# Performance work log

Hardware: AMD Instinct MI355X
Metric: run time of the kernel (lower is better)

The kernel has to match this reference:

```python
"""Two layers of a bidirectional hybrid encoder trunk with Hymba-style parallel head groups.

Each layer: RMSNorm -> ONE combined input projection whose columns are partitioned among
three token mixers (multi-scale centred pooling, bidirectional order-2 Hyena long
convolution, chunked gMLP spatial gating) -> outputs concatenated over head groups ->
ONE output projection -> residual add; then RMSNorm -> gated MLP with a centred depthwise
conv (width 3) between up-projection and activation -> residual add. Final RMSNorm.

Input  x: (BATCH, SEQ, D_MODEL) float32
Output  : (BATCH, SEQ, D_MODEL)
"""
import math
import jax, jax.numpy as jnp
from jax import lax
import numpy as np

D_MODEL = 2048
BATCH = 2
SEQ = 4096
DEPTH = 2

D_MIX = D_MODEL
D_POOL = D_MIX // 4
D_HYENA = 3 * D_MIX // 8
D_GMLP = D_MIX - D_POOL - D_HYENA
POOL_WINDOWS = (2, 4, 8, 16)
N_POOL_GROUPS = len(POOL_WINDOWS)
POOL_GROUP_DIM = D_POOL // N_POOL_GROUPS
FILTER_BANDS = 16
FILTER_EMB = 1 + 2 * FILTER_BANDS
FILTER_HIDDEN = 64
DECAY_TARGET = 1e-2
FAST_DECAY_PCT = 0.3
SLOW_DECAY_PCT = 1.5
CHUNK = 128
GMLP_HEAD_DIM = 128
N_GMLP_HEADS = D_GMLP // GMLP_HEAD_DIM
D_IN_PROJ = D_POOL + 3 * D_HYENA + 2 * D_GMLP
D_FF = 5632
CONV_WIDTH = 3
RMS_EPS = 1e-6
LN_EPS = 1e-5


def rmsnorm(x, g):
    xf = x.astype(jnp.float32)
    y = xf * lax.rsqrt(jnp.mean(xf * xf, axis=-1, keepdims=True) + RMS_EPS)
    return (y * g.astype(jnp.float32)).astype(x.dtype)


def layernorm(x, g, b):
    xf = x.astype(jnp.float32)
    mu = jnp.mean(xf, axis=-1, keepdims=True)
    var = jnp.mean(jnp.square(xf - mu), axis=-1, keepdims=True)
    y = (xf - mu) * lax.rsqrt(var + LN_EPS)
    return (y * g.astype(jnp.float32) + b.astype(jnp.float32)).astype(x.dtype)


def dwconv3(x, w, b):
    """Centred depthwise conv over positions, width 3, zero padding. x (B,L,C), w (3,C), b (C)."""
    L = x.shape[1]
    xp = jnp.pad(x, ((0, 0), (1, 1), (0, 0)))
    return xp[:, :L] * w[0] + xp[:, 1:L + 1] * w[1] + xp[:, 2:] * w[2] + b


def multiscale_pool_mixer(xa, w_pool, b_pool, scale):
    """Mixer A. xa (B,L,D_POOL): 4 channel groups, centred mean over windows 2/4/8/16
    (cumulative-sum form, count excludes padding) minus token, per-group linear, per-channel scale."""
    B, L, _ = xa.shape
    xf = xa.reshape(B, L, N_POOL_GROUPS, POOL_GROUP_DIM).astype(jnp.float32)
    csum = jnp.concatenate([jnp.zeros_like(xf[:, :1]), jnp.cumsum(xf, axis=1)], axis=1)
    t = np.arange(L)
    pooled = []
    for g, w in enumerate(POOL_WINDOWS):
        lo = np.maximum(t - w // 2, 0)
        hi = np.minimum(t + w // 2 - 1, L - 1)
        cnt = (hi - lo + 1).astype(np.float32)
        s = csum[:, hi + 1, g] - csum[:, lo, g]
        pooled.append(s / cnt[None, :, None])
    pooled = jnp.stack(pooled, axis=2)
    diff = (pooled - xf).astype(xa.dtype)
    y = jnp.einsum('blgc,gcd->blgd', diff, w_pool) + b_pool
    return y.reshape(B, L, D_POOL) * scale


def filter_features(L):
    """Positions 0..L-1 -> (L, FILTER_EMB) features [t, cos, -sin] and t in [0,1] (L,1)."""
    t = jnp.linspace(0.0, 1.0, L, dtype=jnp.float32)[:, None]
    w = 2.0 * math.pi * jnp.arange(L, dtype=jnp.float32)[:, None] / L
    f = jnp.linspace(1e-4, FILTER_BANDS - 1, FILTER_BANDS, dtype=jnp.float32)[None, :]
    return jnp.concatenate([t, jnp.cos(f * w), -jnp.sin(f * w)], axis=-1), t


def implicit_filters(feat, t, w1, b1, fr1, w2, b2, fr2, w3):
    """Small sine-activated FFN over positional features times exponential-decay window.
    Returns forward-lag and backward-lag filters, each (L, D_HYENA), float32."""
    f32 = lambda a: a.astype(jnp.float32)
    h = jnp.sin(f32(fr1) * (feat @ f32(w1) + f32(b1)))
    h = jnp.sin(f32(fr2) * (h @ f32(w2) + f32(b2)))
    h = h @ f32(w3)
    deltas = jnp.linspace(math.log(DECAY_TARGET) / SLOW_DECAY_PCT,
                          math.log(DECAY_TARGET) / FAST_DECAY_PCT, D_HYENA, dtype=jnp.float32)
    decay = jnp.exp(-t * jnp.abs(deltas)[None, :])
    return h[:, :D_HYENA] * decay, h[:, D_HYENA:] * decay


def bidirectional_fftconv(z, h_fwd, h_bwd):
    """y[t] = sum_{s<=t} h_fwd[t-s] z[s] + sum_{s>t} h_bwd[s-t] z[s], via FFT of size 2L."""
    B, L, C = z.shape
    k = jnp.concatenate([h_fwd, jnp.zeros((1, C), h_fwd.dtype), h_bwd[:0:-1]], axis=0)
    k_f = jnp.fft.rfft(k, n=2 * L, axis=0)
    z_f = jnp.fft.rfft(z.astype(jnp.float32), n=2 * L, axis=1)
    return jnp.fft.irfft(z_f * k_f[None], n=2 * L, axis=1)[:, :L]


def hyena_mixer(xb, short_w, short_b, h_fwd, h_bwd, d_skip):
    """Mixer B (order 2): x0 * (h * (x1 * v) + D * (x1 * v)) with width-3 convolved projections."""
    xs = dwconv3(xb, short_w, short_b)
    x0, x1, v = jnp.split(xs, 3, axis=-1)
    z = x1 * v
    y = bidirectional_fftconv(z, h_fwd, h_bwd).astype(z.dtype) + d_skip * z
    return x0 * y


def chunked_spatial_gating(xc, ln_g, ln_b, w_s, b_s):
    """Mixer C: gelu -> split u,v -> LayerNorm(v) -> per-head 128x128 position mixing within
    chunks of 128 positions (full, bidirectional) plus bias -> u * gate."""
    B, L, _ = xc.shape
    z = jax.nn.gelu(xc)
    u, v = jnp.split(z, 2, axis=-1)
    v = layernorm(v, ln_g, ln_b).reshape(B, L // CHUNK, CHUNK, N_GMLP_HEADS, GMLP_HEAD_DIM)
    g = jnp.einsum('bnpec,eqp->bnqec', v, w_s) + b_s.T[:, :, None]
    return u * g.reshape(B, L, D_GMLP)


def setup_inputs(seed: int = 0) -> dict:
    key = jax.random.key(seed)
    ks = jax.random.split(key, 27)
    nrm = lambda k, shape, s: s * jax.random.normal(k, shape, jnp.float32)
    c = POOL_GROUP_DIM
    return {
        "x": nrm(ks[0], (BATCH, SEQ, D_MODEL), 1.0),
        "norm_mix": 1.0 + nrm(ks[1], (DEPTH, D_MODEL), 0.05),
        "w_in": nrm(ks[2], (DEPTH, D_MODEL, D_IN_PROJ), D_MODEL ** -0.5),
        "pool_w": nrm(ks[3], (DEPTH, N_POOL_GROUPS, c, c), c ** -0.5),
        "pool_b": nrm(ks[4], (DEPTH, N_POOL_GROUPS, c), 0.02),
        "pool_scale": 1.0 + nrm(ks[5], (DEPTH, D_POOL), 0.1),
        "hy_short_w": nrm(ks[6], (DEPTH, CONV_WIDTH, 3 * D_HYENA), 0.5),
        "hy_short_b": nrm(ks[7], (DEPTH, 3 * D_HYENA), 0.02),
        "hy_filt_w1": nrm(ks[8], (DEPTH, FILTER_EMB, FILTER_HIDDEN), FILTER_EMB ** -0.5),
        "hy_filt_b1": nrm(ks[9], (DEPTH, FILTER_HIDDEN), 0.5),
        "hy_filt_freq1": 1.0 + nrm(ks[10], (DEPTH, FILTER_HIDDEN), 0.1),
        "hy_filt_w2": nrm(ks[11], (DEPTH, FILTER_HIDDEN, FILTER_HIDDEN), FILTER_HIDDEN ** -0.5),
        "hy_filt_b2": nrm(ks[12], (DEPTH, FILTER_HIDDEN), 0.5),
        "hy_filt_freq2": 1.0 + nrm(ks[13], (DEPTH, FILTER_HIDDEN), 0.1),
        "hy_filt_w3": nrm(ks[14], (DEPTH, FILTER_HIDDEN, 2 * D_HYENA), 0.005),
        "hy_skip": nrm(ks[15], (DEPTH, D_HYENA), 0.5),
        "gm_ln_g": 1.0 + nrm(ks[16], (DEPTH, D_GMLP), 0.05),
        "gm_ln_b": nrm(ks[17], (DEPTH, D_GMLP), 0.02),
        "gm_w_s": nrm(ks[18], (DEPTH, N_GMLP_HEADS, CHUNK, CHUNK), CHUNK ** -0.5),
        "gm_b_s": 1.0 + nrm(ks[19], (DEPTH, N_GMLP_HEADS, CHUNK), 0.1),
        "w_out": nrm(ks[20], (DEPTH, D_MIX, D_MODEL), D_MIX ** -0.5),
        "norm_ffn": 1.0 + nrm(ks[21], (DEPTH, D_MODEL), 0.05),
        "ffn_w_up": nrm(ks[22], (DEPTH, D_MODEL, 2 * D_FF), D_MODEL ** -0.5),
        "ffn_conv_w": nrm(ks[23], (DEPTH, CONV_WIDTH, 2 * D_FF), 0.5),
        "ffn_conv_b": nrm(ks[24], (DEPTH, 2 * D_FF), 0.02),
        "ffn_w_down": nrm(ks[25], (DEPTH, D_FF, D_MODEL), D_FF ** -0.5),
        "norm_final": 1.0 + nrm(ks[26], (D_MODEL,), 0.05),
    }


def reference(x, norm_mix, w_in, pool_w, pool_b, pool_scale, hy_short_w, hy_short_b,
              hy_filt_w1, hy_filt_b1, hy_filt_freq1, hy_filt_w2, hy_filt_b2, hy_filt_freq2,
              hy_filt_w3, hy_skip, gm_ln_g, gm_ln_b, gm_w_s, gm_b_s, w_out, norm_ffn,
              ffn_w_up, ffn_conv_w, ffn_conv_b, ffn_w_down, norm_final):
    L = x.shape[1]
    feat, t = filter_features(L)
    a_end = D_POOL
    b_end = D_POOL + 3 * D_HYENA
    for i in range(DEPTH):
        h = rmsnorm(x, norm_mix[i])
        p = h @ w_in[i]
        y_a = multiscale_pool_mixer(p[..., :a_end], pool_w[i], pool_b[i], pool_scale[i])
        h_fwd, h_bwd = implicit_filters(feat, t, hy_filt_w1[i], hy_filt_b1[i], hy_filt_freq1[i],
                                        hy_filt_w2[i], hy_filt_b2[i], hy_filt_freq2[i], hy_filt_w3[i])
        y_b = hyena_mixer(p[..., a_end:b_end], hy_short_w[i], hy_short_b[i], h_fwd, h_bwd, hy_skip[i])
        y_c = chunked_spatial_gating(p[..., b_end:], gm_ln_g[i], gm_ln_b[i], gm_w_s[i], gm_b_s[i])
        x = x + jnp.concatenate([y_a, y_b, y_c], axis=-1) @ w_out[i]
        h = rmsnorm(x, norm_ffn[i])
        up = dwconv3(h @ ffn_w_up[i], ffn_conv_w[i], ffn_conv_b[i])
        gate, val = jnp.split(up, 2, axis=-1)
        x = x + (jax.nn.silu(gate) * val) @ ffn_w_down[i]
    return rmsnorm(x, norm_final)
```

## Files before the change

### kernel.hip

```cpp
#include <hip/hip_runtime.h>
#include <hip/hip_cooperative_groups.h>
#include <cstdio>
namespace cg = cooperative_groups;

#define LAS __attribute__((address_space(3)))
typedef unsigned short bf16_t;
typedef short bf16x8 __attribute__((ext_vector_type(8)));
typedef float f32x4 __attribute__((ext_vector_type(4)));
typedef unsigned u32x4 __attribute__((ext_vector_type(4)));
typedef unsigned u32x2 __attribute__((ext_vector_type(2)));

constexpr int D_MODEL = 2048, SEQ = 4096, NTOK = 8192, D_INP = 4352, D_FF = 5632, D_UP = 11264;
constexpr int D_HY = 768, D_GM = 768;
constexpr int COL_HY = 512, COL_GM = 2816;
constexpr int MIX_HY = 512, MIX_GM = 1280;

constexpr size_t SZ_WT_IN = (size_t)D_INP * D_MODEL * 2, SZ_WT_OUT = (size_t)D_MODEL * D_MODEL * 2, SZ_WT_UP = (size_t)D_UP * D_MODEL * 2, SZ_WT_DN = (size_t)D_MODEL * D_FF * 2;
constexpr size_t SZ_POOLWT = 4 * 128 * 128 * 2, SZ_KF = (size_t)768 * 8192 * 8, SZ_H2 = (size_t)4096 * 64 * 4, SZ_STATS = (size_t)NTOK * 12 * 2 * 4;
constexpr size_t OFF_WT_IN = 0;
constexpr size_t OFF_WT_OUT = OFF_WT_IN + 2 * SZ_WT_IN;
constexpr size_t OFF_WT_UP = OFF_WT_OUT + 2 * SZ_WT_OUT;
constexpr size_t OFF_WT_DN = OFF_WT_UP + 2 * SZ_WT_UP;
constexpr size_t OFF_POOLWT = OFF_WT_DN + 2 * SZ_WT_DN;
constexpr size_t OFF_KF = OFF_POOLWT + 2 * SZ_POOLWT;
constexpr size_t OFF_H2 = OFF_KF + 2 * SZ_KF;
constexpr size_t OFF_STATS = OFF_H2 + 2 * SZ_H2;
constexpr size_t OFF_XA = OFF_STATS + 2 * SZ_STATS;
constexpr size_t OFF_H = OFF_XA + (size_t)NTOK * D_MODEL * 4;
constexpr size_t OFF_R1 = OFF_H + (size_t)(NTOK + 512) * D_MODEL * 2;
constexpr size_t OFF_P = OFF_R1;
constexpr size_t OFF_MIX = OFF_P + (size_t)NTOK * D_INP * 2;
constexpr size_t OFF_ZT = OFF_MIX + (size_t)NTOK * D_MODEL * 2;
constexpr size_t OFF_X0T = OFF_ZT + (size_t)768 * 8192 * 4;
constexpr size_t OFF_UP = OFF_R1;
constexpr size_t OFF_ACT = OFF_R1 + (size_t)NTOK * D_UP * 2;
constexpr size_t OFF_BAR = OFF_ACT + (size_t)NTOK * D_FF * 2;
constexpr size_t WS_END = OFF_BAR + 16384;
static_assert(OFF_X0T + (size_t)768 * 8192 * 4 <= OFF_ACT, "alias region");

constexpr int LDS_BYTES = 139264;
#ifndef PROBE
#define PROBE 0
#endif
#define REP(k) for (int rep_ = 0; rep_ < ((PROBE == (k)) ? 2 : 1); ++rep_)

struct Params {
    const float* in[27];
    float* out;
    unsigned char* ws;
    int ph_lo, ph_hi;
};


__device__ __forceinline__ const float* inp(int i) {
    const __attribute__((address_space(4))) char* ka = (const __attribute__((address_space(4))) char*)__builtin_amdgcn_kernarg_segment_ptr();
    int off = i * 8; asm volatile("" : "+s"(off));
    return *(const float* const __attribute__((address_space(4)))*)(ka + off);
}

__device__ __forceinline__ int tid_l() { int t = threadIdx.x; asm volatile("" : "+v"(t)); return t; }
__device__ __forceinline__ float bf2f(bf16_t b) { return __uint_as_float(((unsigned)b) << 16); }
__device__ __forceinline__ unsigned cvt_pk_bf16(float lo, float hi) { unsigned r; asm volatile("v_cvt_pk_bf16_f32 %0, %1, %2" : "=v"(r) : "v"(lo), "v"(hi)); return r; }
__device__ __forceinline__ float lo_bf(unsigned u) { return __uint_as_float(u << 16); }
__device__ __forceinline__ float hi_bf(unsigned u) { return __uint_as_float(u & 0xffff0000u); }
__device__ __forceinline__ float gelu_tanh(float x) {
    const float y2 = 1.5957691216f * (x + 0.044715f * x * x * x);
    return x * __builtin_amdgcn_rcpf(1.0f + __expf(-y2));
}
__device__ __forceinline__ float silu(float x) { return x * __builtin_amdgcn_rcpf(1.0f + __expf(-x)); }
__device__ __forceinline__ float wave_sum(float v) {
// ... 60 lines not shown
            else XB_SPIN(xb_ld(&bar[XB_TOPGEN]) == tg, bar);
            __builtin_amdgcn_fence(__ATOMIC_ACQUIRE, "agent");
            xb_add(&bar[XB_XGEN(b.x)], 1u);
            asm volatile("s_waitcnt vmcnt(0)" ::: "memory");
        } else {
            XB_SPIN(xb_ld(&bar[XB_XGEN(b.x)]) == gen, bar);
            __builtin_amdgcn_fence(__ATOMIC_ACQUIRE, "agent");
            asm volatile("s_waitcnt vmcnt(0)" ::: "memory");
        }
    }
    __syncthreads();
}


namespace pg8 {
constexpr int BM = 256, BK = 64, HALF = 128, HTB = HALF * BK * 2, STAGE_BYTES = 8 * HTB, NXCD = 8, WGM = 8;
__host__ __device__ __forceinline__ int lds_byte(int r, int c) { const int st = (r >> 4) * 2 + (c >> 5), rr = r & 15, cc = c & 31, ob = rr * 64 + cc * 2; return st * 1024 + (ob ^ (((ob >> 9) & 1) << 5)); }
__host__ __device__ __forceinline__ void stage_rc(int b, int& R, int& C) { const int st = b / 1024, sb = b % 1024, swz = sb ^ (((sb >> 9) & 1) << 5); R = (st >> 1) * 16 + swz / 64; C = (st & 1) * 32 + (swz % 64) / 2; }
__host__ __device__ __forceinline__ int perm32(int rho) { const int n = rho >> 4, i = rho & 15; return 8 * (i >> 2) + 4 * n + (i & 3); }
struct Unit { int pm, pn; };
struct Gemm { const bf16_t* A; const bf16_t* Bt; int M, N, K; };
struct StaticOrder {
    int nM, nN, nwg, G, c;
    __device__ void init(int M, int N, int G_, int c_) { nM = M / BM; nN = N / BM; nwg = nM * nN; G = G_; c = c_; }
    __device__ void init_tiles(int nM_, int nN_, int G_, int c_) { nM = nM_; nN = nN_; nwg = nM * nN; G = G_; c = c_; }
    __device__ bool next(int i, Unit& u) const {
        const long L = (long)i * G + c; if (L >= nwg) return false;
        int wgid = (int)L; { const int q = nwg / NXCD, r = nwg % NXCD, xcd = wgid % NXCD, off = wgid / NXCD; wgid = (xcd < r ? xcd * (q + 1) : r * (q + 1) + (xcd - r) * q) + off; }
        const int nig = WGM * nN, gid = wgid / nig, fm = gid * WGM, gsz = (nM - fm) < WGM ? (nM - fm) : WGM;
        u.pm = fm + ((wgid % nig) % gsz); u.pn = (wgid % nig) / gsz; return true;
    }
};
struct EpiBf16 {
    static constexpr bool PERM = true, CONV = false; static constexpr int GAPA = 0;
    bf16_t* O; int ldc;
    __device__ __forceinline__ void operator()(const f32x4 (&acc)[2][2][4][2], const Unit& u, int wr, int wc, int fr, int fq) const {
        const int row0 = u.pm * BM + wr * 64 + fr; const int col0 = u.pn * BM + wc * 32 + 8 * fq;
#pragma unroll
        for (int ai = 0; ai < 2; ++ai)
#pragma unroll
            for (int m = 0; m < 4; ++m) { bf16_t* rowp = O + (size_t)(row0 + ai * HALF + m * 16) * ldc + col0;
#pragma unroll
                for (int bj = 0; bj < 2; ++bj) { const f32x4 v0 = acc[ai][bj][m][0], v1 = acc[ai][bj][m][1];
                    u32x4 w; w.x = cvt_pk_bf16(v0[0], v0[1]); w.y = cvt_pk_bf16(v0[2], v0[3]); w.z = cvt_pk_bf16(v1[0], v1[1]); w.w = cvt_pk_bf16(v1[2], v1[3]);
                    *(u32x4*)(rowp + bj * HALF) = w; } }
    }
};
struct EpiBf16Gm {
    static constexpr bool PERM = true, CONV = false; static constexpr int GAPA = D_MODEL * 2;
    bf16_t* O; int ldc; float* stats;
    __device__ __forceinline__ void operator()(const f32x4 (&acc)[2][2][4][2], const Unit& u, int wr, int wc, int fr, int fq) const {
        const int row0 = u.pm * BM + wr * 64 + fr; const int col0 = u.pn * BM + wc * 32 + 8 * fq;
        const bool act = u.pn >= 11, st = u.pn >= 14;
#pragma unroll
        for (int ai = 0; ai < 2; ++ai)
#pragma unroll
            for (int m = 0; m < 4; ++m) { const int row = row0 + ai * HALF + m * 16; bf16_t* rowp = O + (size_t)row * ldc + col0; float s1 = 0.f, s2 = 0.f;
#pragma unroll
                for (int bj = 0; bj < 2; ++bj) { f32x4 v0 = acc[ai][bj][m][0], v1 = acc[ai][bj][m][1];
                    if (act) {
#pragma unroll
                        for (int j = 0; j < 4; ++j) { v0[j] = gelu_tanh(v0[j]); v1[j] = gelu_tanh(v1[j]); s1 += v0[j] + v1[j]; s2 += v0[j] * v0[j] + v1[j] * v1[j]; } }
                    u32x4 w; w.x = cvt_pk_bf16(v0[0], v0[1]); w.y = cvt_pk_bf16(v0[2], v0[3]); w.z = cvt_pk_bf16(v1[0], v1[1]); w.w = cvt_pk_bf16(v1[2], v1[3]);
                    *(u32x4*)(rowp + bj * HALF) = w; }
                if (st) { s1 += __shfl_xor(s1, 16, 64); s2 += __shfl_xor(s2, 16, 64); s1 += __shfl_xor(s1, 32, 64); s2 += __shfl_xor(s2, 32, 64);
                    if (fq == 0) *(float2*)(stats + ((size_t)row * 12 + (u.pn - 14) * 4 + wc) * 2) = make_float2(s1, s2); } }
    }
};
__device__ __forceinline__ float dpp_ror1(float v) { return __builtin_bit_cast(float, __builtin_amdgcn_mov_dpp(__builtin_bit_cast(int, v), 0x121, 0xf, 0xf, true)); }
__device__ __forceinline__ float dpp_rol1(float v) { return __builtin_bit_cast(float, __builtin_amdgcn_mov_dpp(__builtin_bit_cast(int, v), 0x12F, 0xf, 0xf, true)); }
struct EpiConvAct {
    static constexpr bool PERM = true, CONV = true; static constexpr int GAPA = 0;
    bf16_t* ACT; const float* cw; const float* cb;
    __device__ __forceinline__ void operator()(const f32x4 (&acc)[2][2][4][2], const Unit& u, int wr, int wc, int fr, int fq) const {
        const bool f0 = fr == 0, f15 = fr == 15;
#pragma unroll
        for (int n = 0; n < 2; ++n) {
            const int cg = 128 * u.pn + 32 * wc + 8 * fq + 4 * n;
            f32x4 wg[3], wv[3];
#pragma unroll
            for (int k = 0; k < 3; ++k) { wg[k] = *(const f32x4*)(cw + k * D_UP + cg); wv[k] = *(const f32x4*)(cw + k * D_UP + D_FF + cg); }
            const f32x4 bg = *(const f32x4*)(cb + cg), bv = *(const f32x4*)(cb + D_FF + cg);
#pragma unroll
            for (int ai = 0; ai < 2; ++ai) { const int pbase = 248 * u.pm + 62 * (2 * ai + wr);
                float rpg[4], rpv[4], lcg[4], lcv[4];
#pragma unroll
                for (int j = 0; j < 4; ++j) { rpg[j] = 0.f; rpv[j] = 0.f; lcg[j] = dpp_rol1(acc[ai][0][0][n][j]); lcv[j] = dpp_rol1(acc[ai][1][0][n][j]); }
#pragma unroll
                for (int m = 0; m < 4; ++m) { const int q = 16 * m + fr, pr = pbase + q; const int G = pr - 1 - (pr > 4097 ? 1 : 0);
                    const f32x4 gc = acc[ai][0][m][n], vc = acc[ai][1][m][n]; float o[4];
#pragma unroll
                    for (int j = 0; j < 4; ++j) {
                        const float rg = dpp_ror1(gc[j]), rv = dpp_ror1(vc[j]);
                        const float gp = (m > 0 && f0) ? rpg[j] : rg, vp = (m > 0 && f0) ? rpv[j] : rv;
                        float gn = lcg[j], vn = lcv[j];
                        if (m < 3) { const float a = dpp_rol1(acc[ai][0][m + 1][n][j]), b = dpp_rol1(acc[ai][1][m + 1][n][j]); gn = f15 ? a : gn; vn = f15 ? b : vn; lcg[j] = a; lcv[j] = b; }
                        rpg[j] = rg; rpv[j] = rv;
                        const float ga = __builtin_fmaf(wg[0][j], gp, __builtin_fmaf(wg[1][j], gc[j], __builtin_fmaf(wg[2][j], gn, bg[j])));
                        float va = __builtin_fmaf(wv[2][j], vn, bv[j]); asm volatile("" : "+v"(va));
                        va = __builtin_fmaf(wv[1][j], vc[j], va); asm volatile("" : "+v"(va));
                        va = __builtin_fmaf(wv[0][j], vp, va);
                        o[j] = silu(ga) * va; }
                    if (q >= 1 && q <= 62 && pr >= 1 && pr != 4097 && pr <= 8193) { u32x2 ow; ow.x = cvt_pk_bf16(o[0], o[1]); ow.y = cvt_pk_bf16(o[2], o[3]); *(u32x2*)(ACT + (size_t)G * D_FF + cg) = ow; } } }
        }
    }
};
template <bool RF32> struct EpiRes {
    static constexpr bool PERM = true, CONV = false; static constexpr int GAPA = 0;
    bf16_t* C; const void* R; int ldc;
    __device__ __forceinline__ void operator()(const f32x4 (&acc)[2][2][4][2], const Unit& u, int wr, int wc, int fr, int fq) const {
        const int row0 = u.pm * BM + wr * 64 + fr, col0 = u.pn * BM + wc * 32 + 8 * fq;
#pragma unroll
        for (int ai = 0; ai < 2; ++ai)
#pragma unroll
            for (int m = 0; m < 4; ++m) { const size_t ro = (size_t)(row0 + ai * HALF + m * 16) * ldc + col0;
#pragma unroll
                for (int bj = 0; bj < 2; ++bj) { f32x4 r0, r1;
                    if (RF32) { const float* rp = (const float*)R + ro + bj * HALF; r0 = *(const f32x4*)rp; r1 = *(const f32x4*)(rp + 4); }
                    else { const u32x4 rr = *(const u32x4*)((const bf16_t*)R + ro + bj * HALF);
                        r0 = (f32x4){lo_bf(rr.x), hi_bf(rr.x), lo_bf(rr.y), hi_bf(rr.y)}; r1 = (f32x4){lo_bf(rr.z), hi_bf(rr.z), lo_bf(rr.w), hi_bf(rr.w)}; }
                    const f32x4 o0 = acc[ai][bj][m][0] + r0, o1 = acc[ai][bj][m][1] + r1;
                    u32x4 w; w.x = cvt_pk_bf16(o0[0], o0[1]); w.y = cvt_pk_bf16(o0[2], o0[3]); w.z = cvt_pk_bf16(o1[0], o1[1]); w.w = cvt_pk_bf16(o1[2], o1[3]);
                    *(u32x4*)(C + ro + bj * HALF) = w; } }
    }
};

template <class Epi, class Sched, int KDIM>
__device__ __forceinline__ void gemm_phase(LAS unsigned char* lds, const Gemm g, const Sched& S, const Epi& E) {
    int tid_ = threadIdx.x; asm volatile("" : "+v"(tid_));
    const int tid = tid_, wid = __builtin_amdgcn_readfirstlane(tid >> 6), lane = tid & 63, wr = wid >> 2, wc = wid & 3, fr = lane & 15, fq = lane >> 4;
    constexpr int K = KDIM, nt = K / BK;
    unsigned voffA[2], voffB[2];
#pragma unroll
    for (int i = 0; i < 2; ++i) { int R, C; stage_rc(tid * 16 + i * 8192, R, C); const int Rb = Epi::PERM ? ((R & ~31) + perm32(R & 31)) : R;
        const int Ra = Epi::CONV ? (62 * (R >> 6) + (R & 63)) : R;
        voffA[i] = (unsigned)(Ra * K + C) * 2u; voffB[i] = (unsigned)(Rb * K + C) * 2u; }
    const size_t kstep = (size_t)(BK * 2);
    const size_t hstep = (size_t)HALF * K * 2;
    const size_t tstep = 2 * hstep;
    const size_t hstepA = Epi::CONV ? (size_t)124 * K * 2 : hstep, tstepA = 2 * hstepA;
    const unsigned ldsw = (unsigned)wid * 1024u;
    const int aoff = lds_byte(wr * 64 + fr, fq * 8), boff = lds_byte(wc * 32 + fr, fq * 8);
#define PG8_SA(b, h) (((b) * 2 + (h)) * HTB)
#define PG8_SB(b, h) ((4 + (b) * 2 + (h)) * HTB)
#define PG8_STAGE(bufoff, gbase, voff) do { _Pragma("unroll") for (int _i = 0; _i < 2; ++_i) \
        __builtin_amdgcn_global_load_lds((const unsigned*)((const char*)(gbase) + (voff)[_i]), (LAS unsigned*)(lds + (bufoff) + ldsw + _i * 8192), 16, 0, 0); } while (0)
#define PG8_LDA(dst, b, h) do { _Pragma("unroll") for (int m = 0; m < 4; ++m) _Pragma("unroll") for (int k = 0; k < 2; ++k) dst[m][k] = *(const LAS bf16x8*)(lds + PG8_SA(b, h) + aoff + m * 2048 + k * 1024); } while (0)
#define PG8_LDB(dst, b, h) do { _Pragma("unroll") for (int n = 0; n < 2; ++n) _Pragma("unroll") for (int k = 0; k < 2; ++k) dst[n][k] = *(const LAS bf16x8*)(lds + PG8_SB(b, h) + boff + n * 2048 + k * 1024); } while (0)
#define PG8_MMA(ai, bj, At, Bt) do { __builtin_amdgcn_s_setprio(1); _Pragma("unroll") for (int m = 0; m < 4; ++m) _Pragma("unroll") for (int n = 0; n < 2; ++n) _Pragma("unroll") for (int k = 0; k < 2; ++k) \
        acc[ai][bj][m][n] = __builtin_amdgcn_mfma_f32_16x16x32_bf16(Bt[n][k], At[m][k], acc[ai][bj][m][n], 0, 0, 0); __builtin_amdgcn_s_setprio(0); } while (0)
#define PG8_WAIT_V(n) asm volatile("s_waitcnt vmcnt(" #n ")" ::: "memory")
#define PG8_WAIT_L(n) asm volatile("s_waitcnt lgkmcnt(" #n ")" ::: "memory")
#define PG8_BAR __builtin_amdgcn_s_barrier()
#define PG8_SCHED __builtin_amdgcn_sched_barrier(0)
    Unit cur, nxt; int ui = 0;
    if (!S.next(0, cur)) return;
// ... 8 lines not shown
                for (int n = 0; n < 2; ++n) acc[a][b][m][n] = (f32x4){0.f, 0.f, 0.f, 0.f};
    bf16x8 At[4][2], B0[2][2], B1[2][2];
    const char* cA = (const char*)g.A + (size_t)cur.pm * tstepA + (cur.pm >= 16 ? Epi::GAPA : 0); const char* cB = (const char*)g.Bt + (size_t)cur.pn * tstep;
    PG8_STAGE(PG8_SB(0, 0), cB, voffB); PG8_STAGE(PG8_SA(0, 0), cA, voffA); PG8_STAGE(PG8_SB(0, 1), cB + hstep, voffB); PG8_STAGE(PG8_SA(0, 1), cA + hstepA, voffA);
    if (wr == 1) PG8_BAR;
    PG8_WAIT_V(4); PG8_BAR;
    PG8_STAGE(PG8_SB(1, 0), cB + kstep, voffB); PG8_STAGE(PG8_SA(1, 0), cA + kstep, voffA); PG8_STAGE(PG8_SB(1, 1), cB + hstep + kstep, voffB);
    PG8_WAIT_V(6); PG8_BAR;
    for (;;) {
        const bool has_next = S.next(ui + 1, nxt);
        const char* nA = has_next ? (const char*)g.A + (size_t)nxt.pm * tstepA + (nxt.pm >= 16 ? Epi::GAPA : 0) : cA; const char* nB = has_next ? (const char*)g.Bt + (size_t)nxt.pn * tstep : cB;
        for (int t = 0; t < nt; t += 2) {
            const bool last = (t == nt - 2);
            const char* a1 = cA + (size_t)(t + 1) * kstep;
            const char* a2 = last ? nA : cA + (size_t)(t + 2) * kstep; const char* b2 = last ? nB : cB + (size_t)(t + 2) * kstep;
            const char* a3 = a2 + kstep; const char* b3 = b2 + kstep;
            PG8_LDB(B0, 0, 0); PG8_SCHED; PG8_LDA(At, 0, 0); PG8_STAGE(PG8_SA(1, 1), a1 + hstepA, voffA);
            PG8_WAIT_L(8); PG8_BAR; PG8_WAIT_L(0); PG8_MMA(0, 0, At, B0); PG8_BAR; PG8_SCHED;
            PG8_LDB(B1, 0, 1); PG8_STAGE(PG8_SB(0, 0), b2, voffB);
            PG8_BAR; PG8_WAIT_L(0); PG8_MMA(0, 1, At, B1); PG8_BAR;
            PG8_LDA(At, 0, 1); PG8_STAGE(PG8_SA(0, 0), a2, voffA);
            PG8_BAR; PG8_WAIT_L(0); PG8_MMA(1, 0, At, B0); PG8_BAR; PG8_SCHED;
            PG8_STAGE(PG8_SB(0, 1), b2 + hstep, voffB);
            PG8_WAIT_V(6); PG8_BAR; PG8_MMA(1, 1, At, B1); PG8_BAR;
            PG8_LDB(B0, 1, 0); PG8_SCHED; PG8_LDA(At, 1, 0); PG8_STAGE(PG8_SA(0, 1), a2 + hstepA, voffA);
            PG8_WAIT_L(8); PG8_BAR; PG8_WAIT_L(0); PG8_MMA(0, 0, At, B0); PG8_BAR; PG8_SCHED;
            PG8_LDB(B1, 1, 1); PG8_STAGE(PG8_SB(1, 0), b3, voffB);
            PG8_BAR; PG8_WAIT_L(0); PG8_MMA(0, 1, At, B1); PG8_BAR;
            PG8_LDA(At, 1, 1); PG8_STAGE(PG8_SA(1, 0), a3, voffA);
            PG8_BAR; PG8_WAIT_L(0); PG8_MMA(1, 0, At, B0); PG8_BAR; PG8_SCHED;
            PG8_STAGE(PG8_SB(1, 1), b3 + hstep, voffB);
            PG8_WAIT_V(6); PG8_BAR; PG8_MMA(1, 1, At, B1); PG8_BAR;
        }
        E(acc, cur, wr, wc, fr, fq);
        if (!has_next) break;
#pragma unroll
        for (int a = 0; a < 2; ++a)
#pragma unroll
            for (int b = 0; b < 2; ++b)
#pragma unroll
                for (int m = 0; m < 4; ++m)
#pragma unroll
                    for (int n = 0; n < 2; ++n) acc[a][b][m][n] = (f32x4){0.f, 0.f, 0.f, 0.f};
        cur = nxt; cA = nA; cB = nB; ++ui;
    }
    PG8_WAIT_V(0);
    if (wr == 0) PG8_BAR;
    PG8_BAR;
#undef PG8_SA
#undef PG8_SB
#undef PG8_STAGE
#undef PG8_LDA
#undef PG8_LDB
#undef PG8_MMA
#undef PG8_WAIT_V
#undef PG8_WAIT_L
#undef PG8_BAR
#undef PG8_SCHED
}
}

__device__ __forceinline__ void convert_tile(const float* __restrict__ W, int K, int N, bf16_t* __restrict__ Wt, int k0, int n0, int orow0, float* tile) {
    const int tid = tid_l();
    { const int r = tid >> 4, c4 = (tid & 15) * 4;
#pragma unroll
      for (int ps = 0; ps < 2; ++ps) { const int rr = r + ps * 32; const float4 v = *(const float4*)(W + (size_t)(k0 + rr) * N + n0 + c4);
          tile[rr * 65 + c4 + 0] = v.x; tile[rr * 65 + c4 + 1] = v.y; tile[rr * 65 + c4 + 2] = v.z; tile[rr * 65 + c4 + 3] = v.w; } }
    __syncthreads();
    { const int n = tid >> 3, k8 = (tid & 7) * 8; float v[8];
#pragma unroll
      for (int j = 0; j < 8; ++j) v[j] = tile[(k8 + j) * 65 + n];
      u32x4 w; w.x = cvt_pk_bf16(v[0], v[1]); w.y = cvt_pk_bf16(v[2], v[3]); w.z = cvt_pk_bf16(v[4], v[5]); w.w = cvt_pk_bf16(v[6], v[7]);
      *(u32x4*)(Wt + (size_t)(orow0 + n) * K + k0 + k8) = w; }
    __syncthreads();
}

constexpr int NI_IN = 32 * 68, NI_OUT = 32 * 32, NI_UP = 32 * 176, NI_DN = 88 * 32, NI_POOL = 16, NI_LAYER = NI_IN + NI_OUT + NI_UP + NI_DN + NI_POOL;
constexpr int NI_FILT = 256;
constexpr int NT3 = 1600;
constexpr int R_OUT = NI_IN, R_UP = NI_IN + NI_OUT, R_DN = NI_IN + NI_OUT + NI_UP, R_POOL = NI_IN + NI_OUT + NI_UP + NI_DN;
__device__ void convert_item(const Params& p, int l, int r, float* lds) {
// ... 187 lines not shown
    radix16<INV>(x, rfr);
#pragma unroll
    for (int k = 0; k < 16; ++k) b[33 * k] = x[k];
}

__device__ void kf_item(const Params& p, int item, unsigned char* smem) {
    const int l = item / 384, cp = item % 384, c0 = 2 * cp;
    const int tid = tid_l();
    float2* B0 = (float2*)smem; float2* B1 = B0 + FFT_BUF;
    const float* KT = (const float*)(p.ws + OFF_ACT) + ((size_t)l * 768 + c0) * 8192 + tid;
    float2 x0[16], x1[16];
#pragma unroll
    for (int k = 0; k < 16; ++k) { x0[k] = make_float2(KT[512 * k], 0.f); x1[k] = make_float2(KT[8192 + 512 * k], 0.f); }
    const float rf = (float)tid * (1.0f / 8192.0f);
    radix16<false>(x0, rf); radix16<false>(x1, rf);
#pragma unroll
    for (int k = 0; k < 16; ++k) { B0[phys(tid + 512 * k)] = x0[k]; B1[phys(tid + 512 * k)] = x1[k]; }
    __syncthreads();
    { const float r2 = launder_f((float)(tid & 31) * (1.0f / 512.0f)); fft_pass2<false>(B0, tid, r2); fft_pass2<false>(B1, tid, r2); }
    __syncthreads();
    { const int blk = tid & 255, ch = tid >> 8; float2* B = ch ? B1 : B0; float2 y[32];
#pragma unroll
      for (int k = 0; k < 32; ++k) y[k] = B[blk * 33 + k];
      radix32<false>(y);
      float2* KF = (float2*)(p.ws + OFF_KF) + ((size_t)l * 768 + c0 + ch) * 8192 + blk * 2; const float sc = 1.0f / 8192.0f;
#pragma unroll
      for (int k = 0; k < 32; k += 2) *(float4*)(KF + (k >> 1) * 512) = make_float4(y[k].x * sc, y[k].y * sc, y[k + 1].x * sc, y[k + 1].y * sc); }
    __syncthreads();
}

template <bool XF32> __device__ void norm_phase(const void* __restrict__ xin, const float* __restrict__ g, bf16_t* hb, float* hf) {
    const int tid = tid_l(); const int lane = tid & 63; const int gw = blockIdx.x * 8 + (tid >> 6), nw = gridDim.x * 8;
    for (int row = gw; row < NTOK; row += nw) {
        float4 v[8]; float ss = 0.f;
#pragma unroll
        for (int i = 0; i < 8; ++i) {
            if (XF32) v[i] = *(const float4*)((const float*)xin + (size_t)row * D_MODEL + i * 256 + lane * 4);
            else { const u32x2 u = *(const u32x2*)((const bf16_t*)xin + (size_t)row * D_MODEL + i * 256 + lane * 4); v[i] = make_float4(lo_bf(u.x), hi_bf(u.x), lo_bf(u.y), hi_bf(u.y)); }
            ss += v[i].x * v[i].x + v[i].y * v[i].y + v[i].z * v[i].z + v[i].w * v[i].w; }
        ss = wave_sum(ss);
        const float rs = rsqrtf(ss * (1.0f / D_MODEL) + 1e-6f);
#pragma unroll
        for (int i = 0; i < 8; ++i) { const float4 gg = *(const float4*)(g + i * 256 + lane * 4);
            const float y0 = v[i].x * rs * gg.x, y1 = v[i].y * rs * gg.y, y2 = v[i].z * rs * gg.z, y3 = v[i].w * rs * gg.w;
            if (hb) { u32x2 w; w.x = cvt_pk_bf16(y0, y1); w.y = cvt_pk_bf16(y2, y3); *(u32x2*)(hb + (size_t)(row + 1 + (row >> 12)) * D_MODEL + i * 256 + lane * 4) = w; }
            else { *(float4*)(hf + (size_t)row * D_MODEL + i * 256 + lane * 4) = make_float4(y0, y1, y2, y3); } }
    }
}

__device__ void pool_item(const Params& p, int l, int item, unsigned char* smem) {
    const int tt = item >> 2, g = item & 3;
    const int tid = tid_l(), lane = tid & 63, w = tid >> 6, fr = lane & 15, fq = lane >> 4;
    const bf16_t* P = (const bf16_t*)(p.ws + OFF_P); bf16_t* MIX = (bf16_t*)(p.ws + OFF_MIX);
    const int row0 = tt * 128, b0 = (row0 / SEQ) * SEQ;
    float* X = (float*)smem;
    bf16_t* A = (bf16_t*)(smem + 144 * 129 * 4);
    for (int idx = tid; idx < 144 * 16; idx += 512) { const int r = idx >> 4, c8 = (idx & 15) * 8; const int row = row0 - 8 + r;
        u32x4 v = (u32x4){0u, 0u, 0u, 0u};
        if (row >= b0 && row < b0 + SEQ) v = *(const u32x4*)(P + (size_t)row * D_INP + g * 128 + c8);
        float* xp = X + r * 129 + c8;
        xp[0] = lo_bf(v.x); xp[1] = hi_bf(v.x); xp[2] = lo_bf(v.y); xp[3] = hi_bf(v.y); xp[4] = lo_bf(v.z); xp[5] = hi_bf(v.z); xp[6] = lo_bf(v.w); xp[7] = hi_bf(v.w); }
    __syncthreads();
    { const int c = tid & 127, tq = tid >> 7; const int hw = 1 << g;
      const float* xc = X + (tq * 32 + 8) * 129 + c;
      float s = 0.f;
      for (int q = -hw; q < hw; ++q) s += xc[q * 129];
      const int tb = row0 + tq * 32 - b0;
#pragma unroll 8
      for (int i = 0; i < 32; ++i) { const int t = tb + i; const int lo = max(t - hw, 0), hi = min(t + hw - 1, SEQ - 1);
          const float d = s * __builtin_amdgcn_rcpf((float)(hi - lo + 1)) - xc[i * 129];
          A[(tq * 32 + i) * 136 + c] = (bf16_t)(cvt_pk_bf16(d, 0.f) & 0xffffu);
          s += xc[(i + hw) * 129] - xc[(i - hw) * 129]; } }
    __syncthreads();
    const bf16_t* Wt = (const bf16_t*)(p.ws + OFF_POOLWT + l * SZ_POOLWT) + g * 128 * 128;
    f32x4 acc[8];
#pragma unroll
    for (int nb = 0; nb < 8; ++nb) acc[nb] = (f32x4){0.f, 0.f, 0.f, 0.f};
#pragma unroll
    for (int ks = 0; ks < 4; ++ks) {
// ... 232 lines not shown
              if (bid >= rem) for (int rep_ = 0; rep_ < (PROBE == 11 ? 2 : 1); ++rep_) {
                  if (l == 0) { for (int it = bid - rem; it < 768; it += G - rem) kf_item(p, it, smem); convert_range4(p, 1, 0, NI_IN / 4, bid - rem, G - rem, (float*)smem); convert_range4(p, 0, R_DN + NT3, (NI_DN - NT3) / 4, bid - rem, G - rem, (float*)smem); }
                  else { convert_range4(p, 1, R_OUT, (NI_OUT + NI_UP) / 4, bid - rem, G - rem, (float*)smem); convert_range4(p, 1, R_DN + NT3, (NI_DN - NT3) / 4, bid - rem, G - rem, (float*)smem); } } }
        STEP_END
        STEP_BEGIN
            for (int it = bid; it < 768; it += G) hypre_item(p, l, it, smem);
        STEP_END
        STEP_BEGIN
            for (int rep_ = 0; rep_ < (PROBE == 13 ? 2 : 1); ++rep_) {
            unsigned* wq = (unsigned*)(p.ws + OFF_BAR) + 3500 + l + 8 * rep_;
            for (;;) {
                __syncthreads();
                if (threadIdx.x == 0) xst[2] = atomicAdd(wq, 1u);
                __syncthreads();
                const int it = __builtin_amdgcn_readfirstlane((int)xst[2]);
                constexpr int NCH = (NI_OUT + NI_UP) / 8, NMIX = 384 + 128 + 256;
                int mi = it, ch = -1;
                if (l == 0) { if (it < 2 * NMIX) { if (it & 1) { ch = it >> 1; mi = -1; } else mi = it >> 1; } else { ch = NMIX + (it - 2 * NMIX); mi = -1; } }
                if (l == 0 ? it >= NMIX + NCH : it >= NMIX) break;
                if (ch >= 0) { if (ch < NCH) convert_range4(p, 0, R_OUT + ch * 8, 2, 0, 1, (float*)smem); }
                else if (mi < 384) fft_item(p, l, mi, smem); else if (mi < 512) gmlp_item(p, l, mi - 384, smem); else pool_item(p, l, mi - 512, smem);
            }
            }
#if PROBE == 21
            for (int it = bid; it < 256; it += G) pool_item(p, l, it, smem);
#elif PROBE == 22
            for (int it = bid; it < 128; it += G) gmlp_item(p, l, it, smem);
#elif PROBE == 3
            for (int it = bid; it < 384; it += G) fft_item(p, l, it, smem);
#endif
        STEP_END
        STEP_BEGIN
            pg8::Gemm g{(const bf16_t*)(p.ws + OFF_MIX), (const bf16_t*)(p.ws + OFF_WT_OUT + l * SZ_WT_OUT), NTOK, D_MODEL, D_MODEL}; pg8::StaticOrder S; S.init(NTOK, D_MODEL, G, bid);
            if (l == 0) { pg8::EpiRes<true> E{XA, inp(0), D_MODEL}; pg8::gemm_phase<pg8::EpiRes<true>, pg8::StaticOrder, D_MODEL>((LAS unsigned char*)smem, g, S, E); }
            else { pg8::EpiRes<false> E{XA, XA, D_MODEL}; pg8::gemm_phase<pg8::EpiRes<false>, pg8::StaticOrder, D_MODEL>((LAS unsigned char*)smem, g, S, E); }
        STEP_END
        STEP_BEGIN
            norm_phase<false>(XA, inp(21) + l * D_MODEL, H, nullptr);
        STEP_END
        STEP_BEGIN
            pg8::Gemm g{H, (const bf16_t*)(p.ws + OFF_WT_UP + l * SZ_WT_UP), NTOK, D_UP, D_MODEL}; pg8::StaticOrder S; S.init_tiles(34, D_UP / 256, G, bid);
            pg8::EpiConvAct E{(bf16_t*)(p.ws + OFF_ACT), inp(23) + (size_t)l * 3 * D_UP, inp(24) + (size_t)l * D_UP};
            pg8::gemm_phase<pg8::EpiConvAct, pg8::StaticOrder, D_MODEL>((LAS unsigned char*)smem, g, S, E);
#if PROBE == 7
            pg8::gemm_phase<pg8::EpiConvAct, pg8::StaticOrder, D_MODEL>((LAS unsigned char*)smem, g, S, E);
#endif
            { const int rem = (34 * (D_UP / 256)) % G; if (bid >= rem) convert_range4(p, l, R_DN, NT3 / 4, bid - rem, G - rem, (float*)smem); }
        STEP_END
        STEP_BEGIN
            pg8::Gemm g{(const bf16_t*)(p.ws + OFF_ACT), (const bf16_t*)(p.ws + OFF_WT_DN + l * SZ_WT_DN), NTOK, D_MODEL, D_FF}; pg8::StaticOrder S; S.init(NTOK, D_MODEL, G, bid);
            pg8::EpiRes<false> E{XA, XA, D_MODEL};
            pg8::gemm_phase<pg8::EpiRes<false>, pg8::StaticOrder, D_FF>((LAS unsigned char*)smem, g, S, E);
        STEP_END
        STEP_BEGIN
            if (l == 0) norm_phase<false>(XA, inp(1) + D_MODEL, H, nullptr); else norm_phase<false>(XA, inp(26), nullptr, p.out);
        STEP_END
    }
}

constexpr int N_STEPS = 17;
#ifndef MULTI_LAUNCH
#define MULTI_LAUNCH 0
#endif

extern "C" void kernel_launch(void* const* d_in, const int* in_sizes, int n_in, void* d_out, int out_size, void* d_ws, size_t ws_size, hipStream_t stream) {
    static int grid = 0;
    if (grid == 0) {
        if (n_in != 27 || ws_size < WS_END) { fprintf(stderr, "kernel_launch: need 27 inputs and %zu bytes of workspace (got %d, %zu)\n", (size_t)WS_END, n_in, ws_size); grid = -1; return; }
        int dev = 0, cus = 0, per_cu = 0;
        hipGetDevice(&dev); hipDeviceGetAttribute(&cus, hipDeviceAttributeMultiprocessorCount, dev);
        if (hipFuncSetAttribute((const void*)fwd_megakernel, hipFuncAttributeMaxDynamicSharedMemorySize, LDS_BYTES) != hipSuccess) { fprintf(stderr, "kernel_launch: hipFuncSetAttribute failed\n"); grid = -1; return; }
        if (hipOccupancyMaxActiveBlocksPerMultiprocessor(&per_cu, (const void*)fwd_megakernel, 512, LDS_BYTES) != hipSuccess || per_cu < 1) { fprintf(stderr, "kernel_launch: occupancy query gave %d\n", per_cu); per_cu = 1; }
        (void)hipGetLastError();
        grid = cus * 1;
    }
    if (grid < 0) return;
    if (hipMemsetAsync((char*)d_ws + OFF_BAR, 0, 16384, stream) != hipSuccess) { fprintf(stderr, "kernel_launch: memset failed\n"); return; }
    Params p{};
    for (int i = 0; i < 27; ++i) p.in[i] = (const float*)d_in[i];
    p.out = (float*)d_out; p.ws = (unsigned char*)d_ws;
#if MULTI_LAUNCH
    for (int s = 0; s < N_STEPS; ++s) { p.ph_lo = s; p.ph_hi = s + 1; hipLaunchKernelGGL(fwd_megakernel, dim3(grid), dim3(512), LDS_BYTES, stream, p); }
#else
    p.ph_lo = 0; p.ph_hi = N_STEPS;
    void* args[] = {&p};
    hipError_t e = hipLaunchCooperativeKernel((const void*)fwd_megakernel, dim3(grid), dim3(512), args, LDS_BYTES, stream);
    if (e != hipSuccess) fprintf(stderr, "cooperative launch failed: %s (grid %d)\n", hipGetErrorString(e), grid);
#endif
}
```

Before: 1.994 ms.

## Fuse residual RMSNorm into output and down-projection GEMM epilogues via row-block spin sync

Replaces the residual-add epilogues of the output and down-projection GEMMs with an epilogue that also computes per-row partial sums of squares. It publishes them to a workspace buffer and waits on a per-row-block counter until all 8 column tiles have arrived. It then applies the RMSNorm and writes the normalized bf16 (or final fp32) output directly. This removes four separate norm phases and their grid barriers, and the residual re-read. The price is a spin-wait inside the GEMM that could stall or deadlock if the tiles of a row block are not co-resident. The standalone norm_phase is also rewritten to use wider 8-element loads.

```diff
diff --git a/kernel.hip b/kernel.hip
--- a/kernel.hip
+++ b/kernel.hip
@@ -35,7 +35,8 @@
 constexpr size_t OFF_UP = OFF_R1;
 constexpr size_t OFF_ACT = OFF_R1 + (size_t)NTOK * D_UP * 2;
 constexpr size_t OFF_BAR = OFF_ACT + (size_t)NTOK * D_FF * 2;
-constexpr size_t WS_END = OFF_BAR + 16384;
+constexpr size_t OFF_SSP = OFF_BAR + 16384;
+constexpr size_t WS_END = OFF_SSP + (size_t)4 * NTOK * 32 * 4;
 static_assert(OFF_X0T + (size_t)768 * 8192 * 4 <= OFF_ACT, "alias region");
 
 constexpr int LDS_BYTES = 139264;
@@ -162,7 +163,7 @@
     }
 };
 struct EpiBf16 {
-    static constexpr bool PERM = true, CONV = false; static constexpr int GAPA = 0;
+    static constexpr bool PERM = true, CONV = false, AFTER_DRAIN = false; static constexpr int GAPA = 0;
     bf16_t* O; int ldc;
     __device__ __forceinline__ void operator()(const f32x4 (&acc)[2][2][4][2], const Unit& u, int wr, int wc, int fr, int fq) const {
         const int row0 = u.pm * BM + wr * 64 + fr; const int col0 = u.pn * BM + wc * 32 + 8 * fq;
@@ -177,7 +178,7 @@
     }
 };
 struct EpiBf16Gm {
-    static constexpr bool PERM = true, CONV = false; static constexpr int GAPA = D_MODEL * 2;
+    static constexpr bool PERM = true, CONV = false, AFTER_DRAIN = false; static constexpr int GAPA = D_MODEL * 2;
     bf16_t* O; int ldc; float* stats;
     __device__ __forceinline__ void operator()(const f32x4 (&acc)[2][2][4][2], const Unit& u, int wr, int wc, int fr, int fq) const {
         const int row0 = u.pm * BM + wr * 64 + fr; const int col0 = u.pn * BM + wc * 32 + 8 * fq;
@@ -200,7 +201,7 @@
 __device__ __forceinline__ float dpp_ror1(float v) { return __builtin_bit_cast(float, __builtin_amdgcn_mov_dpp(__builtin_bit_cast(int, v), 0x121, 0xf, 0xf, true)); }
 __device__ __forceinline__ float dpp_rol1(float v) { return __builtin_bit_cast(float, __builtin_amdgcn_mov_dpp(__builtin_bit_cast(int, v), 0x12F, 0xf, 0xf, true)); }
 struct EpiConvAct {
-    static constexpr bool PERM = true, CONV = true; static constexpr int GAPA = 0;
+    static constexpr bool PERM = true, CONV = true, AFTER_DRAIN = false; static constexpr int GAPA = 0;
     bf16_t* ACT; const float* cw; const float* cb;
     __device__ __forceinline__ void operator()(const f32x4 (&acc)[2][2][4][2], const Unit& u, int wr, int wc, int fr, int fq) const {
         const bool f0 = fr == 0, f15 = fr == 15;
@@ -235,23 +236,52 @@
         }
     }
 };
-template <bool RF32> struct EpiRes {
-    static constexpr bool PERM = true, CONV = false; static constexpr int GAPA = 0;
-    bf16_t* C; const void* R; int ldc;
-    __device__ __forceinline__ void operator()(const f32x4 (&acc)[2][2][4][2], const Unit& u, int wr, int wc, int fr, int fq) const {
+template <bool RF32, bool FINAL> struct EpiResNorm {
+    static constexpr bool PERM = true, CONV = false, AFTER_DRAIN = true; static constexpr int GAPA = 0;
+    bf16_t* C; const void* R; int ldc; const float* gain; bf16_t* Hout; float* Fout; float* ssp; unsigned* cnt;
+    __device__ __forceinline__ void operator()(f32x4 (&acc)[2][2][4][2], const Unit& u, int wr, int wc, int fr, int fq) const {
         const int row0 = u.pm * BM + wr * 64 + fr, col0 = u.pn * BM + wc * 32 + 8 * fq;
 #pragma unroll
         for (int ai = 0; ai < 2; ++ai)
 #pragma unroll
-            for (int m = 0; m < 4; ++m) { const size_t ro = (size_t)(row0 + ai * HALF + m * 16) * ldc + col0;
+            for (int m = 0; m < 4; ++m) { const int row = row0 + ai * HALF + m * 16; const size_t ro = (size_t)row * ldc + col0; float sq = 0.f;
 #pragma unroll
                 for (int bj = 0; bj < 2; ++bj) { f32x4 r0, r1;
                     if (RF32) { const float* rp = (const float*)R + ro + bj * HALF; r0 = *(const f32x4*)rp; r1 = *(const f32x4*)(rp + 4); }
                     else { const u32x4 rr = *(const u32x4*)((const bf16_t*)R + ro + bj * HALF);
                         r0 = (f32x4){lo_bf(rr.x), hi_bf(rr.x), lo_bf(rr.y), hi_bf(rr.y)}; r1 = (f32x4){lo_bf(rr.z), hi_bf(rr.z), lo_bf(rr.w), hi_bf(rr.w)}; }
-                    const f32x4 o0 = acc[ai][bj][m][0] + r0, o1 = acc[ai][bj][m][1] + r1;
-                    u32x4 w; w.x = cvt_pk_bf16(o0[0], o0[1]); w.y = cvt_pk_bf16(o0[2], o0[3]); w.z = cvt_pk_bf16(o1[0], o1[1]); w.w = cvt_pk_bf16(o1[2], o1[3]);
-                    *(u32x4*)(C + ro + bj * HALF) = w; } }
+                    const f32x4 o0 = acc[ai][bj][m][0] + r0, o1 = acc[ai][bj][m][1] + r1; acc[ai][bj][m][0] = o0; acc[ai][bj][m][1] = o1;
+                    sq += o0[0] * o0[0] + o0[1] * o0[1] + o0[2] * o0[2] + o0[3] * o0[3] + o1[0] * o1[0] + o1[1] * o1[1] + o1[2] * o1[2] + o1[3] * o1[3]; }
+                sq += __shfl_xor(sq, 16, 64); sq += __shfl_xor(sq, 32, 64);
+                if (fq == 0) __hip_atomic_store(ssp + (size_t)row * 32 + u.pn * 4 + wc, sq, __ATOMIC_RELAXED, __HIP_MEMORY_SCOPE_AGENT); }
+        asm volatile("s_waitcnt vmcnt(0)" ::: "memory");
+        __syncthreads();
+        if (threadIdx.x == 0) {
+            __hip_atomic_fetch_add(cnt + u.pm, 1u, __ATOMIC_RELAXED, __HIP_MEMORY_SCOPE_AGENT);
+            unsigned spins = 0;
+            while (__hip_atomic_load(cnt + u.pm, __ATOMIC_RELAXED, __HIP_MEMORY_SCOPE_AGENT) < 8u) { __builtin_amdgcn_s_sleep(2); if (++spins > (1u << 22)) break; }
+            __builtin_amdgcn_fence(__ATOMIC_ACQUIRE, "agent");
+            asm volatile("s_waitcnt vmcnt(0)" ::: "memory");
+        }
+        __syncthreads();
+        f32x4 g0[2], g1[2];
+#pragma unroll
+        for (int bj = 0; bj < 2; ++bj) { g0[bj] = *(const f32x4*)(gain + col0 + bj * HALF); g1[bj] = *(const f32x4*)(gain + col0 + bj * HALF + 4); }
+#pragma unroll
+        for (int ai = 0; ai < 2; ++ai)
+#pragma unroll
+            for (int m = 0; m < 4; ++m) { const int row = row0 + ai * HALF + m * 16; const size_t ro = (size_t)row * ldc + col0;
+                const f32x4* q = (const f32x4*)(ssp + (size_t)row * 32 + 8 * fq); const f32x4 a = q[0] + q[1];
+                float v = (a[0] + a[1]) + (a[2] + a[3]); v += __shfl_xor(v, 16, 64); v += __shfl_xor(v, 32, 64);
+                const float rs = rsqrtf(v * (1.0f / D_MODEL) + 1e-6f);
+#pragma unroll
+                for (int bj = 0; bj < 2; ++bj) { const f32x4 o0 = acc[ai][bj][m][0], o1 = acc[ai][bj][m][1];
+                    if (!FINAL) { u32x4 w; w.x = cvt_pk_bf16(o0[0], o0[1]); w.y = cvt_pk_bf16(o0[2], o0[3]); w.z = cvt_pk_bf16(o1[0], o1[1]); w.w = cvt_pk_bf16(o1[2], o1[3]);
+                        *(u32x4*)(C + ro + bj * HALF) = w; }
+                    const f32x4 y0 = o0 * rs * g0[bj], y1 = o1 * rs * g1[bj];
+                    if (FINAL) { float* op = Fout + ro + bj * HALF; *(f32x4*)op = y0; *(f32x4*)(op + 4) = y1; }
+                    else { u32x4 w; w.x = cvt_pk_bf16(y0[0], y0[1]); w.y = cvt_pk_bf16(y0[2], y0[3]); w.z = cvt_pk_bf16(y1[0], y1[1]); w.w = cvt_pk_bf16(y1[2], y1[3]);
+                        *(u32x4*)(Hout + (size_t)(row + 1 + (row >> 12)) * ldc + col0 + bj * HALF) = w; } } }
     }
 };
 
@@ -326,7 +356,7 @@
             PG8_STAGE(PG8_SB(1, 1), b3 + hstep, voffB);
             PG8_WAIT_V(6); PG8_BAR; PG8_MMA(1, 1, At, B1); PG8_BAR;
         }
-        E(acc, cur, wr, wc, fr, fq);
+        if constexpr (!Epi::AFTER_DRAIN) E(acc, cur, wr, wc, fr, fq);
         if (!has_next) break;
 #pragma unroll
         for (int a = 0; a < 2; ++a)
@@ -341,6 +371,7 @@
     PG8_WAIT_V(0);
     if (wr == 0) PG8_BAR;
     PG8_BAR;
+    if constexpr (Epi::AFTER_DRAIN) E(acc, cur, wr, wc, fr, fq);
 #undef PG8_SA
 #undef PG8_SB
 #undef PG8_STAGE
@@ -594,19 +625,22 @@
 template <bool XF32> __device__ void norm_phase(const void* __restrict__ xin, const float* __restrict__ g, bf16_t* hb, float* hf) {
     const int tid = tid_l(); const int lane = tid & 63; const int gw = blockIdx.x * 8 + (tid >> 6), nw = gridDim.x * 8;
     for (int row = gw; row < NTOK; row += nw) {
-        float4 v[8]; float ss = 0.f;
-#pragma unroll
-        for (int i = 0; i < 8; ++i) {
-            if (XF32) v[i] = *(const float4*)((const float*)xin + (size_t)row * D_MODEL + i * 256 + lane * 4);
-            else { const u32x2 u = *(const u32x2*)((const bf16_t*)xin + (size_t)row * D_MODEL + i * 256 + lane * 4); v[i] = make_float4(lo_bf(u.x), hi_bf(u.x), lo_bf(u.y), hi_bf(u.y)); }
-            ss += v[i].x * v[i].x + v[i].y * v[i].y + v[i].z * v[i].z + v[i].w * v[i].w; }
+        float v[4][8]; float ss = 0.f;
+#pragma unroll
+        for (int i = 0; i < 4; ++i) { const size_t o = (size_t)row * D_MODEL + i * 512 + lane * 8;
+            if (XF32) { const float4 a = *(const float4*)((const float*)xin + o), b = *(const float4*)((const float*)xin + o + 4);
+                v[i][0] = a.x; v[i][1] = a.y; v[i][2] = a.z; v[i][3] = a.w; v[i][4] = b.x; v[i][5] = b.y; v[i][6] = b.z; v[i][7] = b.w; }
+            else { const u32x4 u = *(const u32x4*)((const bf16_t*)xin + o);
+                v[i][0] = lo_bf(u.x); v[i][1] = hi_bf(u.x); v[i][2] = lo_bf(u.y); v[i][3] = hi_bf(u.y); v[i][4] = lo_bf(u.z); v[i][5] = hi_bf(u.z); v[i][6] = lo_bf(u.w); v[i][7] = hi_bf(u.w); }
+#pragma unroll
+            for (int j = 0; j < 8; ++j) ss += v[i][j] * v[i][j]; }
         ss = wave_sum(ss);
         const float rs = rsqrtf(ss * (1.0f / D_MODEL) + 1e-6f);
 #pragma unroll
-        for (int i = 0; i < 8; ++i) { const float4 gg = *(const float4*)(g + i * 256 + lane * 4);
-            const float y0 = v[i].x * rs * gg.x, y1 = v[i].y * rs * gg.y, y2 = v[i].z * rs * gg.z, y3 = v[i].w * rs * gg.w;
-            if (hb) { u32x2 w; w.x = cvt_pk_bf16(y0, y1); w.y = cvt_pk_bf16(y2, y3); *(u32x2*)(hb + (size_t)(row + 1 + (row >> 12)) * D_MODEL + i * 256 + lane * 4) = w; }
-            else { *(float4*)(hf + (size_t)row * D_MODEL + i * 256 + lane * 4) = make_float4(y0, y1, y2, y3); } }
+        for (int i = 0; i < 4; ++i) { const int c = i * 512 + lane * 8; const float4 ga = *(const float4*)(g + c), gb = *(const float4*)(g + c + 4);
+            const float y0 = v[i][0] * rs * ga.x, y1 = v[i][1] * rs * ga.y, y2 = v[i][2] * rs * ga.z, y3 = v[i][3] * rs * ga.w, y4 = v[i][4] * rs * gb.x, y5 = v[i][5] * rs * gb.y, y6 = v[i][6] * rs * gb.z, y7 = v[i][7] * rs * gb.w;
+            if (hb) { u32x4 w; w.x = cvt_pk_bf16(y0, y1); w.y = cvt_pk_bf16(y2, y3); w.z = cvt_pk_bf16(y4, y5); w.w = cvt_pk_bf16(y6, y7); *(u32x4*)(hb + (size_t)(row + 1 + (row >> 12)) * D_MODEL + c) = w; }
+            else { float* op = hf + (size_t)row * D_MODEL + c; *(float4*)op = make_float4(y0, y1, y2, y3); *(float4*)(op + 4) = make_float4(y4, y5, y6, y7); } }
     }
 }
 
@@ -905,11 +939,9 @@
         STEP_END
         STEP_BEGIN
             pg8::Gemm g{(const bf16_t*)(p.ws + OFF_MIX), (const bf16_t*)(p.ws + OFF_WT_OUT + l * SZ_WT_OUT), NTOK, D_MODEL, D_MODEL}; pg8::StaticOrder S; S.init(NTOK, D_MODEL, G, bid);
-            if (l == 0) { pg8::EpiRes<true> E{XA, inp(0), D_MODEL}; pg8::gemm_phase<pg8::EpiRes<true>, pg8::StaticOrder, D_MODEL>((LAS unsigned char*)smem, g, S, E); }
-            else { pg8::EpiRes<false> E{XA, XA, D_MODEL}; pg8::gemm_phase<pg8::EpiRes<false>, pg8::StaticOrder, D_MODEL>((LAS unsigned char*)smem, g, S, E); }
-        STEP_END
-        STEP_BEGIN
-            norm_phase<false>(XA, inp(21) + l * D_MODEL, H, nullptr);
+            float* ssp = (float*)(p.ws + OFF_SSP) + (size_t)(2 * l) * NTOK * 32; unsigned* pc = (unsigned*)(p.ws + OFF_BAR) + 3600 + 64 * l;
+            if (l == 0) { pg8::EpiResNorm<true, false> E{XA, inp(0), D_MODEL, inp(21) + l * D_MODEL, H, nullptr, ssp, pc}; pg8::gemm_phase<pg8::EpiResNorm<true, false>, pg8::StaticOrder, D_MODEL>((LAS unsigned char*)smem, g, S, E); }
+            else { pg8::EpiResNorm<false, false> E{XA, XA, D_MODEL, inp(21) + l * D_MODEL, H, nullptr, ssp, pc}; pg8::gemm_phase<pg8::EpiResNorm<false, false>, pg8::StaticOrder, D_MODEL>((LAS unsigned char*)smem, g, S, E); }
         STEP_END
         STEP_BEGIN
             pg8::Gemm g{H, (const bf16_t*)(p.ws + OFF_WT_UP + l * SZ_WT_UP), NTOK, D_UP, D_MODEL}; pg8::StaticOrder S; S.init_tiles(34, D_UP / 256, G, bid);
@@ -922,16 +954,14 @@
         STEP_END
         STEP_BEGIN
             pg8::Gemm g{(const bf16_t*)(p.ws + OFF_ACT), (const bf16_t*)(p.ws + OFF_WT_DN + l * SZ_WT_DN), NTOK, D_MODEL, D_FF}; pg8::StaticOrder S; S.init(NTOK, D_MODEL, G, bid);
-            pg8::EpiRes<false> E{XA, XA, D_MODEL};
-            pg8::gemm_phase<pg8::EpiRes<false>, pg8::StaticOrder, D_FF>((LAS unsigned char*)smem, g, S, E);
+            float* ssp = (float*)(p.ws + OFF_SSP) + (size_t)(2 * l + 1) * NTOK * 32; unsigned* pc = (unsigned*)(p.ws + OFF_BAR) + 3600 + 64 * l + 32;
+            if (l == 0) { pg8::EpiResNorm<false, false> E{XA, XA, D_MODEL, inp(1) + D_MODEL, H, nullptr, ssp, pc}; pg8::gemm_phase<pg8::EpiResNorm<false, false>, pg8::StaticOrder, D_FF>((LAS unsigned char*)smem, g, S, E); }
+            else { pg8::EpiResNorm<false, true> E{XA, XA, D_MODEL, inp(26), nullptr, p.out, ssp, pc}; pg8::gemm_phase<pg8::EpiResNorm<false, true>, pg8::StaticOrder, D_FF>((LAS unsigned char*)smem, g, S, E); }
         STEP_END
-        STEP_BEGIN
-            if (l == 0) norm_phase<false>(XA, inp(1) + D_MODEL, H, nullptr); else norm_phase<false>(XA, inp(26), nullptr, p.out);
-        STEP_END
-    }
-}
-
-constexpr int N_STEPS = 17;
+    }
+}
+
+constexpr int N_STEPS = 13;
 #ifndef MULTI_LAUNCH
 #define MULTI_LAUNCH 0
 #endif
```

Result: faster. 1.948 ms (-2.3%).
